# Optimization experiments

Hardware: AMD Instinct MI355X
Metric: run time of the kernel (lower is better)

Reference implementation:

```python
"""Hybrid decoder layer stack: parallel MoBA block-sparse attention and differential attention branches
merged by per-channel sigmoid gates, a squared-ReLU MLP channel mixer, sandwich RMSNorm around every
sub-layer, and gated per-layer input embeddings.

Inputs:  x (BATCH, SEQ, D_MODEL) float32 residual stream; p (DEPTH, BATCH, SEQ, 256) float32 per-layer inputs;
         per-layer parameters stacked along a leading DEPTH axis.
Output:  (BATCH, SEQ, D_MODEL) residual stream after DEPTH layers.
"""
import math
import jax, jax.numpy as jnp
from jax import lax
import numpy as np

D_MODEL = 2048
BATCH = 2
SEQ = 16384
DEPTH = 1

HEAD_DIM = 128
MOBA_HEADS = D_MODEL // (2 * HEAD_DIM)
MOBA_BLOCK = 256
MOBA_TOPK = 3
MOBA_Q_CHUNK = 64
DIFF_HEADS = D_MODEL // (4 * HEAD_DIM)
DIFF_V_DIM = 2 * HEAD_DIM
DIFF_Q_BLOCK = 128
ROT_DIM = HEAD_DIM // 4
ROPE_THETA = 500000.0
D_FF = 4 * D_MODEL
PLE_DIM = 256
NORM_EPS = 1e-6
MOBA_WIDTH = MOBA_HEADS * HEAD_DIM
DIFF_QK_WIDTH = DIFF_HEADS * 2 * HEAD_DIM
DIFF_V_WIDTH = DIFF_HEADS * DIFF_V_DIM
IN_WIDTH = 3 * MOBA_WIDTH + 2 * DIFF_QK_WIDTH + DIFF_V_WIDTH + 2 * D_MODEL


F32 = jnp.float32


def rmsnorm(x, g):
    xf = x.astype(F32)
    y = xf * lax.rsqrt(jnp.mean(xf * xf, axis=-1, keepdims=True) + NORM_EPS)
    return (y * g.astype(F32)).astype(x.dtype)


def partial_rope(x, pos_f):
    half = ROT_DIM // 2
    inv_freq = 1.0 / (ROPE_THETA ** (jnp.arange(half, dtype=F32) * 2.0 / ROT_DIM))
    ang = pos_f[:, None] * inv_freq[None, :]
    cos, sin = jnp.cos(ang), jnp.sin(ang)
    xf = x.astype(F32)
    x1 = xf[..., :half]
    x2 = xf[..., half:ROT_DIM]
    out = jnp.concatenate([x1 * cos - x2 * sin, x2 * cos + x1 * sin, xf[..., ROT_DIM:]], axis=-1)
    return out.astype(x.dtype)


def moba_attention(q, k, v):
    B, H, S, Dh = q.shape
    nb = -(-S // MOBA_BLOCK)
    topk = min(MOBA_TOPK, nb)
    pad = nb * MOBA_BLOCK - S
    k_p = jnp.pad(k, ((0, 0), (0, 0), (0, pad), (0, 0)))
    v_p = jnp.pad(v, ((0, 0), (0, 0), (0, pad), (0, 0)))
    k_blk = k_p.reshape(B, H, nb, MOBA_BLOCK, Dh)
    v_blk = v_p.reshape(B, H, nb, MOBA_BLOCK, Dh)
    k_mean = jnp.mean(k_blk.astype(F32), axis=3)
    nc = S // MOBA_Q_CHUNK
    q_ch = jnp.moveaxis(q.reshape(B, H, nc, MOBA_Q_CHUNK, Dh), 2, 0)
    bi = jnp.arange(B)[:, None, None, None]
    hi = jnp.arange(H)[None, :, None, None]
    blk_ids = jnp.arange(nb)
    scale = Dh ** -0.5

    def chunk(args):
        ci, qc = args
        q_start = ci * MOBA_Q_CHUNK
        cur = q_start // MOBA_BLOCK
        gate = jnp.einsum('bhqd,bhnd->bhqn', qc.astype(F32), k_mean)
        gate = jnp.where(blk_ids < cur, gate, -jnp.inf)
        _, idx = lax.top_k(gate, topk)
        valid = idx < cur
        k_sel = k_blk[bi, hi, idx]
        v_sel = v_blk[bi, hi, idx]
        s_sel = jnp.einsum('bhqd,bhqjkd->bhqjk', qc, k_sel).astype(F32) * scale
        s_sel = jnp.where(valid[..., None], s_sel, -jnp.inf)
        s_sel = s_sel.reshape(B, H, MOBA_Q_CHUNK, topk * MOBA_BLOCK)
        own0 = cur * MOBA_BLOCK
        k_own = lax.dynamic_slice_in_dim(k_p, own0, MOBA_BLOCK, axis=2)
        v_own = lax.dynamic_slice_in_dim(v_p, own0, MOBA_BLOCK, axis=2)
        s_own = jnp.einsum('bhqd,bhkd->bhqk', qc, k_own).astype(F32) * scale
        q_pos = q_start + jnp.arange(MOBA_Q_CHUNK)
        k_pos = own0 + jnp.arange(MOBA_BLOCK)
        s_own = jnp.where(k_pos[None, :] <= q_pos[:, None], s_own, -jnp.inf)
        probs = jax.nn.softmax(jnp.concatenate([s_sel, s_own], axis=-1), axis=-1).astype(v.dtype)
        p_sel = probs[..., :topk * MOBA_BLOCK].reshape(B, H, MOBA_Q_CHUNK, topk, MOBA_BLOCK)
        p_own = probs[..., topk * MOBA_BLOCK:]
        return (jnp.einsum('bhqjk,bhqjkd->bhqd', p_sel, v_sel)
                + jnp.einsum('bhqk,bhkd->bhqd', p_own, v_own))

    out = lax.map(chunk, (jnp.arange(nc), q_ch))
    return jnp.moveaxis(out, 0, 2).reshape(B, H, S, Dh)


def diff_attention(q, k, v, lam, sub_g, lambda_init):
    B, H, _, S, Dh = q.shape
    nq = S // DIFF_Q_BLOCK
    q_bl = jnp.moveaxis(q.reshape(B, H, 2, nq, DIFF_Q_BLOCK, Dh), 3, 0)
    k_pos = jnp.arange(S)
    scale = Dh ** -0.5

    def block(args):
        bidx, qb = args
        s = jnp.einsum('bhcqd,bhckd->bhcqk', qb, k).astype(F32) * scale
        q_pos = bidx * DIFF_Q_BLOCK + jnp.arange(DIFF_Q_BLOCK)
        s = jnp.where(k_pos[None, :] <= q_pos[:, None], s, -jnp.inf)
        pr = jax.nn.softmax(s, axis=-1)
        attn = (pr[:, :, 0] - lam * pr[:, :, 1]).astype(v.dtype)
        return jnp.einsum('bhqk,bhkd->bhqd', attn, v)

    out = lax.map(block, (jnp.arange(nq), q_bl))
    out = jnp.moveaxis(out, 0, 2).reshape(B, H, S, DIFF_V_DIM)
    return (rmsnorm(out, sub_g) * (1.0 - lambda_init)).astype(v.dtype)


def setup_inputs(seed: int = 0) -> dict:
    key = jax.random.key(seed)
    ks = jax.random.split(key, 24)
    n = lambda k_, shape, s: jax.random.normal(k_, shape, F32) * s
    gain = lambda k_, dim: 1.0 + 0.02 * jax.random.normal(k_, (DEPTH, dim), F32)
    return {
        "x": n(ks[0], (BATCH, SEQ, D_MODEL), 1.0),
        "p": n(ks[1], (DEPTH, BATCH, SEQ, PLE_DIM), 1.0),
        "w_in": n(ks[2], (DEPTH, D_MODEL, IN_WIDTH), D_MODEL ** -0.5),
        "w_br_moba": n(ks[3], (DEPTH, MOBA_WIDTH, D_MODEL), MOBA_WIDTH ** -0.5),
        "w_br_diff": n(ks[4], (DEPTH, DIFF_V_WIDTH, D_MODEL), DIFF_V_WIDTH ** -0.5),
        "w_out": n(ks[5], (DEPTH, D_MODEL, D_MODEL), D_MODEL ** -0.5),
        "lambda_q1": n(ks[6], (DEPTH, HEAD_DIM), 0.1),
        "lambda_k1": n(ks[7], (DEPTH, HEAD_DIM), 0.1),
        "lambda_q2": n(ks[8], (DEPTH, HEAD_DIM), 0.1),
        "lambda_k2": n(ks[9], (DEPTH, HEAD_DIM), 0.1),
        "diff_subln_g": gain(ks[10], DIFF_V_DIM),
        "g_mix_pre": gain(ks[11], D_MODEL),
        "g_mix_post": gain(ks[12], D_MODEL),
        "w_up": n(ks[13], (DEPTH, D_MODEL, D_FF), D_MODEL ** -0.5),
        "w_down": n(ks[14], (DEPTH, D_FF, D_MODEL), D_FF ** -0.5),
        "g_mlp_pre": gain(ks[15], D_MODEL),
        "g_mlp_post": gain(ks[16], D_MODEL),
        "w_ple_proj": n(ks[17], (DEPTH, PLE_DIM, D_MODEL), PLE_DIM ** -0.5),
        "w_ple_gate": n(ks[18], (DEPTH, D_MODEL, D_MODEL), D_MODEL ** -0.5),
        "g_ple_pre": gain(ks[19], D_MODEL),
        "g_ple_post": gain(ks[20], D_MODEL),
    }


def reference(x, p, w_in, w_br_moba, w_br_diff, w_out, lambda_q1, lambda_k1, lambda_q2, lambda_k2,
              diff_subln_g, g_mix_pre, g_mix_post, w_up, w_down, g_mlp_pre, g_mlp_post,
              w_ple_proj, w_ple_gate, g_ple_pre, g_ple_post):
    B, S, _ = x.shape
    pos_f = jnp.arange(S, dtype=F32)
    widths = [MOBA_WIDTH, MOBA_WIDTH, MOBA_WIDTH, DIFF_QK_WIDTH, DIFF_QK_WIDTH, DIFF_V_WIDTH, D_MODEL]
    split_points = [int(v) for v in np.cumsum(widths)]
    h = x
    for i in range(DEPTH):
        lambda_init = 0.8 - 0.6 * math.exp(-0.3 * i)
        u = rmsnorm(h, g_mix_pre[i])
        proj = u @ w_in[i]
        qa, ka, va, qb, kb, vb, ga, gb = jnp.split(proj, split_points, axis=-1)
        to_heads = lambda t: t.reshape(B, S, MOBA_HEADS, HEAD_DIM).transpose(0, 2, 1, 3)
        qa = partial_rope(to_heads(qa), pos_f)
        ka = partial_rope(to_heads(ka), pos_f)
        va = to_heads(va)
        oa = moba_attention(qa, ka, va)
        to_sub = lambda t: t.reshape(B, S, DIFF_HEADS, 2, HEAD_DIM).transpose(0, 2, 3, 1, 4)
        qb = partial_rope(to_sub(qb), pos_f)
        kb = partial_rope(to_sub(kb), pos_f)
        vb = vb.reshape(B, S, DIFF_HEADS, DIFF_V_DIM).transpose(0, 2, 1, 3)
        lam = (jnp.exp(jnp.sum(lambda_q1[i].astype(F32) * lambda_k1[i].astype(F32)))
               - jnp.exp(jnp.sum(lambda_q2[i].astype(F32) * lambda_k2[i].astype(F32)))
               + lambda_init)
        ob = diff_attention(qb, kb, vb, lam, diff_subln_g[i], lambda_init)
        ya = oa.transpose(0, 2, 1, 3).reshape(B, S, MOBA_WIDTH) @ w_br_moba[i]
        yb = ob.transpose(0, 2, 1, 3).reshape(B, S, DIFF_V_WIDTH) @ w_br_diff[i]
        mixed = jax.nn.sigmoid(ga) * ya + jax.nn.sigmoid(gb) * yb
        h = h + rmsnorm(mixed @ w_out[i], g_mix_post[i])
        u2 = rmsnorm(h, g_mlp_pre[i])
        ff = jnp.square(jax.nn.relu(u2 @ w_up[i])) @ w_down[i]
        h = h + rmsnorm(ff, g_mlp_post[i])
        gate = jax.nn.sigmoid(rmsnorm(h, g_ple_pre[i]) @ w_ple_gate[i])
        e = (p[i] @ w_ple_proj[i]) * gate
        h = h + rmsnorm(e, g_ple_post[i])
    return h
```

## Files before the change

### kernel.hip

```cpp
#include <hip/hip_runtime.h>
#include <hip/hip_bf16.h>
#include <cstdio>
#include <cstdint>
#include <cmath>
namespace pg8 {
#define PG8_LAS __attribute__((address_space(3)))
typedef unsigned short bf16_t;
typedef short bf16x8 __attribute__((ext_vector_type(8)));
typedef float f32x4 __attribute__((ext_vector_type(4)));
typedef unsigned u32x4 __attribute__((ext_vector_type(4)));
constexpr int BM = 256, BK = 64, HALF = 128, HTB = HALF * BK * 2  , STAGE_BYTES = 8 * HTB, NXCD = 8, WGM = 8;

__host__ __device__ __forceinline__ int lds_byte(int r, int c) { const int st = (r >> 4) * 2 + (c >> 5), rr = r & 15, cc = c & 31, ob = rr * 64 + cc * 2; return st * 1024 + (ob ^ (((ob >> 9) & 1) << 5)); }
__host__ __device__ __forceinline__ void stage_rc(int b, int& R, int& C) { const int st = b / 1024, sb = b % 1024, swz = sb ^ (((sb >> 9) & 1) << 5); R = (st >> 1) * 16 + swz / 64; C = (st & 1) * 32 + (swz % 64) / 2; }
__host__ __device__ __forceinline__ int perm32(int rho) { const int n = rho >> 4, i = rho & 15; return 8 * (i >> 2) + 4 * n + (i & 3); }

struct Unit { int pm, pn; };
struct Gemm { const bf16_t* A; const bf16_t* Bt; int M, N, K; };

struct StaticOrder {
    int nM, nN, nwg, G, c;
    __host__ __device__ void init(int M, int N, int G_, int c_) { nM = M / BM; nN = N / BM; nwg = nM * nN; G = G_; c = c_; }
    __host__ __device__ bool next(int i, Unit& u) const {
        const long L = (long)i * G + c; if (L >= nwg) return false;
// ... 202 lines not shown
    const float NEG = -__builtin_inff();
#pragma unroll
    for (int r = 0; r < 16; ++r) {
        const int c = (r & 3) + 8 * (r >> 2);
        if ((unsigned)(dq - c) >= W) p0[r] = NEG;
        if ((unsigned)(dq - c - 32) >= W) p1[r] = NEG;
    }
}
__device__ __forceinline__ void partialSM(f32x16& p0, f32x16& p1, float& m_reg, float& mn, float& alpha) {
    float pmax = p0[0]; for (int r = 1; r < 16; ++r) pmax = fmaxf(pmax, p0[r]); for (int r = 0; r < 16; ++r) pmax = fmaxf(pmax, p1[r]);
    { auto rr = __builtin_amdgcn_permlane32_swap(__float_as_uint(pmax), __float_as_uint(pmax), false, false);
      pmax = fmaxf(__uint_as_float(rr[0]), __uint_as_float(rr[1])); }
    constexpr float C2 = 1.4426950408889634f * SCALE;
    if (__builtin_expect(__all((pmax - m_reg) * SCALE <= THR), 1)) { mn = m_reg; alpha = 1.f; }
    else { mn = fmaxf(m_reg, pmax); alpha = __builtin_amdgcn_exp2f((m_reg - mn) * C2); m_reg = mn; }
    const float mnL = -mn * C2;
    for (int r = 0; r < 16; ++r) p0[r] = fmaf(p0[r], C2, mnL); for (int r = 0; r < 16; ++r) p1[r] = fmaf(p1[r], C2, mnL);
    for (int r = 0; r < 16; ++r) p0[r] = __builtin_amdgcn_exp2f(p0[r]);
}
__device__ __forceinline__ void finishSM(f32x16& p0, f32x16& p1, float alpha, float& l_reg, bf16x8& pa0, bf16x8& pa1, bf16x8& pa2, bf16x8& pa3) {
    for (int r = 0; r < 16; ++r) p1[r] = __builtin_amdgcn_exp2f(p1[r]);
    float ps = 0; for (int r = 0; r < 16; ++r) ps += p0[r]; for (int r = 0; r < 16; ++r) ps += p1[r];
    { auto rr = __builtin_amdgcn_permlane32_swap(__float_as_uint(ps), __float_as_uint(ps), false, false);
      ps = __uint_as_float(rr[0]) + __uint_as_float(rr[1]); }
    l_reg = l_reg * alpha + ps;
#define PK4(P, B_, OUT) do { unsigned a0 = cvtpk(P[B_+0], P[B_+1]), a1 = cvtpk(P[B_+2], P[B_+3]);                          \
        unsigned b0 = cvtpk(P[B_+4], P[B_+5]), b1 = cvtpk(P[B_+6], P[B_+7]);                                             \
        auto r0 = __builtin_amdgcn_permlane32_swap(a0, b0, false, false); auto r1 = __builtin_amdgcn_permlane32_swap(a1, b1, false, false); \
        u32x4 w = {r0[0], r1[0], r0[1], r1[1]}; OUT = *reinterpret_cast<bf16x8*>(&w); } while (0)
    PK4(p0, 0, pa0); PK4(p0, 8, pa1); PK4(p1, 0, pa2); PK4(p1, 8, pa3);
#undef PK4
}
template <int KB, bool SK>
__device__ __forceinline__ void qkt(f32x16& p0, f32x16& p1, const char* K_lds, int r32, int hi, const char* qlds, bool act) {
    if (SK && !act) { const float NEG = -__builtin_inff();
#pragma unroll
        for (int r = 0; r < 16; ++r) { p0[r] = NEG; p1[r] = NEG; } return; }
    p0 = f32x16{}; p1 = f32x16{};
    const char* kb[4];
#pragma unroll
    for (int dd = 0; dd < 4; ++dd) kb[dd] = K_lds + KB * SHM_K + KSWZ(r32, (dd * 16 + hi * 8) * 2);
#pragma unroll
    for (int d0 = 0; d0 < 8; ++d0) { const char* a = kb[d0 & 3] + (d0 >> 2) * 128;
        bf16x8 b0 = *reinterpret_cast<const bf16x8*>(a);
        bf16x8 b1 = *reinterpret_cast<const bf16x8*>(a + 32 * 256);
        const bf16x8 qf = *reinterpret_cast<const bf16x8*>(qlds + d0 * 1024);
        p0 = __builtin_amdgcn_mfma_f32_32x32x16_bf16(b0, qf, p0, 0, 0, 0);
        p1 = __builtin_amdgcn_mfma_f32_32x32x16_bf16(b1, qf, p1, 0, 0, 0); }
}
template <int VB, bool SK>
__device__ __forceinline__ void pv_tile(f32x16* o, int vb0, bf16x8 pa0, bf16x8 pa1, bf16x8 pa2, bf16x8 pa3, bool act) {
    if (SK && !act) return;
#define TRRD(dst, off) asm volatile("ds_read_b64_tr_b16 %0, %1 offset:%2" : "=&v"(dst) : "v"(vb0), "i"(off) : "memory")
#define PV_D0(d0) do { s16x4 l0, l1, l2, l3, h0, h1, h2, h3; constexpr int b_ = VB * SHM_V + v_rd_off(d0, 0, 0);     \
        TRRD(l0, b_); TRRD(h0, b_ + 2048); TRRD(l1, b_ + 4096); TRRD(h1, b_ + 6144); TRRD(l2, b_ + 8192); TRRD(h2, b_ + 10240); TRRD(l3, b_ + 12288); TRRD(h3, b_ + 14336); \
        asm volatile("s_waitcnt lgkmcnt(0)" ::: "memory"); SBAR();                 \
        o[d0] = __builtin_amdgcn_mfma_f32_32x32x16_bf16(pa0, (bf16x8){l0[0], l0[1], l0[2], l0[3], h0[0], h0[1], h0[2], h0[3]}, o[d0], 0, 0, 0);   \
        o[d0] = __builtin_amdgcn_mfma_f32_32x32x16_bf16(pa1, (bf16x8){l1[0], l1[1], l1[2], l1[3], h1[0], h1[1], h1[2], h1[3]}, o[d0], 0, 0, 0);   \
        o[d0] = __builtin_amdgcn_mfma_f32_32x32x16_bf16(pa2, (bf16x8){l2[0], l2[1], l2[2], l2[3], h2[0], h2[1], h2[2], h2[3]}, o[d0], 0, 0, 0);   \
        o[d0] = __builtin_amdgcn_mfma_f32_32x32x16_bf16(pa3, (bf16x8){l3[0], l3[1], l3[2], l3[3], h3[0], h3[1], h3[2], h3[3]}, o[d0], 0, 0, 0); } while (0)
    PV_D0(0); PV_D0(1); PV_D0(2); PV_D0(3);
#undef PV_D0
#undef TRRD
}

template <class TIn, class TOut> struct BlockRef { const TIn* Q; const TIn* K; const TIn* V; TOut* O; int P0; int ldo; const int* rows; const int* dst; float* stat; };
template <class TIn> struct Seam {
    bf16x8 qr[8];
    bf16x8 st_v0, st_v1, st_k0, st_k1; f32x4 sf0, sf1, sf2, sf3;
    f32x4 tq[16];
};
__device__ __forceinline__ int swa_jlo(int P0, int W) { const int lowk = P0 - W + 1; return lowk > 0 ? lowk / KVBLK : 0; }
#define ROW(p, k0, rr) ((p) + (size_t)((k0) + (rr)) * D + sc)
#define VMW() asm volatile("s_waitcnt vmcnt(0)" ::: "memory")
#define VMWN(n) asm volatile("s_waitcnt vmcnt(%0)" :: "i"(n) : "memory")
#define SLOAD_H(Kp, Vp, k0) do { S.st_v0 = load8<TIn>(ROW(Vp, k0, sr)); S.st_v1 = load8<TIn>(ROW(Vp, k0, 32 + sr));              \
                         S.st_k0 = load8<TIn>(ROW(Kp, k0, sr)); S.st_k1 = load8<TIn>(ROW(Kp, k0, 32 + sr)); } while (0)
#define SWRITE_HK(bf) do { *(bf16x8*)(K_lds + (bf) * SHM_K + kws) = S.st_k0; *(bf16x8*)(K_lds + (bf) * SHM_K + kws + 32 * 256) = S.st_k1; } while (0)
#define SWRITE_HV(bf) do { *(bf16x8*)(V_lds + (bf) * SHM_V + vst0) = S.st_v0; *(bf16x8*)(V_lds + (bf) * SHM_V + vst1) = S.st_v1; } while (0)
#define SWRITE_H(bf) do { SWRITE_HV(bf); SWRITE_HK(bf); } while (0)
#define SLOAD_F(p, k0) do { S.sf0 = *(const f32x4*)ROW(p, k0, sr); S.sf1 = *(const f32x4*)(ROW(p, k0, sr) + 4);                \
                            S.sf2 = *(const f32x4*)ROW(p, k0, 32 + sr); S.sf3 = *(const f32x4*)(ROW(p, k0, 32 + sr) + 4); } while (0)
#define SWRITE_KF(bf) do { *(bf16x8*)(K_lds + (bf) * SHM_K + kws) = pack8(S.sf0, S.sf1); *(bf16x8*)(K_lds + (bf) * SHM_K + kws + 32 * 256) = pack8(S.sf2, S.sf3); } while (0)
#define SWRITE_VF(bf) do { *(bf16x8*)(V_lds + (bf) * SHM_V + vst0) = pack8(S.sf0, S.sf1); *(bf16x8*)(V_lds + (bf) * SHM_V + vst1) = pack8(S.sf2, S.sf3); } while (0)
template <class TIn, class TOut>
__device__ __forceinline__ void causal_swa_prime(const BlockRef<TIn, TOut>& cur, int W, char* lds, Seam<TIn>& S) {
    constexpr bool F32 = same_t<TIn, float>::v;
    const int tid = threadIdx.x, wid = __builtin_amdgcn_readfirstlane(tid >> 6), lane = tid & 63, r32 = lane & 31, hi = lane >> 5;
    const int sr = tid >> 4, sc = (tid & 15) * 8, kws = KSWZ(sr, sc * 2); char* K_lds = lds + 2 * SHM_V;
    const int kb0 = swa_jlo(cur.P0, W) * KVBLK;
    { const size_t qrow_ = cur.rows ? (size_t)cur.rows[wid * QBLK + r32] : (size_t)(wid * QBLK + r32);
      for (int d0 = 0; d0 < 8; ++d0) S.qr[d0] = load8<TIn>(cur.Q + qrow_ * D + d0 * 16 + hi * 8); }
    if constexpr (F32) { SLOAD_F((const float*)cur.K, kb0); VMW(); SWRITE_KF(0); SBAR(); SLOAD_F((const float*)cur.V, kb0); }
    else { SLOAD_H(cur.K, cur.V, kb0); VMW(); SWRITE_HK(0); }
    __syncthreads();
}
template <class TIn, class TOut>
__device__ __forceinline__ void causal_swa_block(const BlockRef<TIn, TOut>& cur, const BlockRef<TIn, TOut>& nxt, int skv, int W, char* lds, Seam<TIn>& S) {
    constexpr bool F32 = same_t<TIn, float>::v;
    const int tid = threadIdx.x, wid = __builtin_amdgcn_readfirstlane(tid >> 6), lane = tid & 63, r32 = lane & 31, hi = lane >> 5;
    const int j_lo = swa_jlo(cur.P0, W);
    int j_hi = (cur.P0 + QB - 1) / KVBLK + 1; if (j_hi > skv / KVBLK) j_hi = skv / KVBLK;
    const int NT = j_hi - j_lo;
    const int kbn = swa_jlo(nxt.P0, W) * KVBLK;
    const int qlo = cur.P0 + wid * QBLK, qm = qlo + r32 - 4 * hi;
    char* V_lds = lds; char* K_lds = lds + 2 * SHM_V;
    float* ws = (float*)(lds + 2 * SHM_V + 2 * SHM_K) + wid * 64; float* li_l = ws, * al_l = ws + 32;
    float m_reg = -1e30f, l_reg = 0; f32x16 o[4] = {};
    const int sr = tid >> 4, sc = (tid & 15) * 8, vst0 = v_st(sr, sc), vst1 = v_st(32 + sr, sc), kws = KSWZ(sr, sc * 2);
    const int vb0 = (int)(uintptr_t)V_lds + v_rd_base(lane);
    const TIn* Kh = cur.K; const TIn* Vh = cur.V;
    char* qlds = lds + QLDS_OFF + wid * 8192 + lane * 16;
#pragma unroll
    for (int d0 = 0; d0 < 8; ++d0) *reinterpret_cast<bf16x8*>(qlds + d0 * 1024) = S.qr[d0];
#define RESC(a) do { if (__any((a) < 1.f)) { if (hi == 0) al_l[r32] = (a); asm volatile("s_waitcnt lgkmcnt(0)" ::: "memory");              \
                     for (int d_ = 0; d_ < 4; ++d_) for (int r = 0; r < 16; ++r) o[d_][r] *= al_l[crow(r, hi)]; } } while (0)
#define KBASE(t) ((j_lo + (t)) * KVBLK)
#define ACT(t) (KBASE(t) <= qlo + QBLK - 1 && KBASE(t) + KVBLK - 1 >= qlo - W + 1)
#define MASKT(P0_, P1_, t) do { const int kb_ = KBASE(t); if ((!SK || ACT(t)) && (kb_ + KVBLK - 1 > qlo || kb_ <= qlo + QBLK - 1 - W)) mask_tile(P0_, P1_, qm - kb_, (unsigned)W); } while (0)
    constexpr int NQL = F32 ? 16 : 8;
    constexpr bool SK = WSKIP && !F32;
#define SEAM_K0() do { VMWN(NQL); if constexpr (F32) { SWRITE_KF(0); SBAR(); SLOAD_F((const float*)nxt.V, kbn); } else { SWRITE_HK(0); } SBAR(); } while (0)
    f32x16 pA0, pA1, pB0, pB1; float mnA, mnB, alA, alB; bf16x8 pa0, pa1, pa2, pa3;
    if constexpr (F32) { VMW(); SWRITE_VF(0); SBAR(); } else { SWRITE_HV(0); SBAR(); }
    if (NT > 1) { if constexpr (F32) SLOAD_F((const float*)Kh, KBASE(1)); else SLOAD_H(Kh, Vh, KBASE(1)); }
    SBAR(); qkt<0, SK>(pA0, pA1, K_lds, r32, hi, qlds, ACT(0));
    if constexpr (F32) { if (NT > 1) { VMW(); SWRITE_KF(1); SBAR(); SLOAD_F((const float*)Vh, KBASE(1)); } }
    MASKT(pA0, pA1, 0); partialSM(pA0, pA1, m_reg, mnA, alA);
    if (NT > 1) { VMW(); if constexpr (F32) { SWRITE_VF(1); SBAR(); if (NT > 2) SLOAD_F((const float*)Kh, KBASE(2)); } else SWRITE_H(1); }
    __syncthreads();
#define HALF_STEP(PX0, PX1, mnX, alX, PY0, PY1, alY, t, KB, VB, SB) do {                                                      \
        SBAR(); qkt<KB, SK>(PX0, PX1, K_lds, r32, hi, qlds, ACT(t));                                             \
        finishSM(PY0, PY1, alY, l_reg, pa0, pa1, pa2, pa3); SBAR();                                                           \
        if ((t) + 1 < NT) { if constexpr (F32) { VMW(); SWRITE_KF(SB); SBAR(); SLOAD_F((const float*)Vh, KBASE((t) + 1)); }  \
                            else { SLOAD_H(Kh, Vh, KBASE((t) + 1)); } SBAR(); }                                               \
        pv_tile<VB, SK>(o, vb0, pa0, pa1, pa2, pa3, ACT((t) - 1)); MASKT(PX0, PX1, (t)); partialSM(PX0, PX1, m_reg, mnX, alX);                                        \
        __syncthreads();                                                                                                      \
        if ((t) + 1 < NT) { VMW(); if constexpr (F32) { SWRITE_VF(SB); SBAR(); if ((t) + 2 < NT) SLOAD_F((const float*)Kh, KBASE((t) + 2)); } \
                            else { SWRITE_H(SB); } }                                                                          \
        RESC(alX); __syncthreads(); } while (0)
    for (int t = 1; t + 1 < NT; t += 2) {
        HALF_STEP(pB0, pB1, mnB, alB, pA0, pA1, alA, t, 1, 0, 0);
        HALF_STEP(pA0, pA1, mnA, alA, pB0, pB1, alB, t + 1, 0, 1, 1);
    }
    const bool even = (NT & 1) == 0;
    if (even) { SBAR(); qkt<1, SK>(pB0, pB1, K_lds, r32, hi, qlds, ACT(NT - 1)); SBAR(); }
#define QROW(e) (nxt.Q + (size_t)(wid * QBLK + r32) * D + ((e) >> 1) * 16 + hi * 8 + ((e) & 1) * 4)
    if constexpr (F32) { SLOAD_F((const float*)nxt.K, kbn); SBAR();
#pragma unroll
        for (int e = 0; e < 8; ++e) S.tq[e] = *(const f32x4*)QROW(e); }
    else { const size_t qrown_ = nxt.rows ? (size_t)nxt.rows[wid * QBLK + r32] : (size_t)(wid * QBLK + r32);
        SLOAD_H(nxt.K, nxt.V, kbn); SBAR();
#pragma unroll
        for (int d0 = 0; d0 < 8; ++d0) S.qr[d0] = load8<TIn>(nxt.Q + qrown_ * D + d0 * 16 + hi * 8); }
    SBAR();
    finishSM(pA0, pA1, alA, l_reg, pa0, pa1, pa2, pa3); SBAR();
    if constexpr (F32) {
#pragma unroll
        for (int e = 8; e < 16; ++e) S.tq[e] = *(const f32x4*)QROW(e); SBAR(); }
#undef QROW
    pv_tile<0, SK>(o, vb0, pa0, pa1, pa2, pa3, ACT(even ? NT - 2 : NT - 1));
    if (even) { MASKT(pB0, pB1, NT - 1); partialSM(pB0, pB1, m_reg, mnB, alB); __syncthreads(); RESC(alB);
        finishSM(pB0, pB1, alB, l_reg, pa0, pa1, pa2, pa3); SBAR(); pv_tile<1, SK>(o, vb0, pa0, pa1, pa2, pa3, ACT(NT - 1)); }
    SBAR(); SEAM_K0();
    if (hi == 0) li_l[r32] = l_reg; asm volatile("s_waitcnt lgkmcnt(0)" ::: "memory");
    float rli[16];
#pragma unroll
    for (int r = 0; r < 16; ++r) rli[r] = __builtin_amdgcn_rcpf(li_l[crow(r, hi)]);
    if (cur.dst) {
        { const int dme_ = cur.dst[wid * QBLK + r32]; if (hi == 0 && dme_ >= 0) { float2 st_; st_.x = m_reg; st_.y = l_reg; *(float2*)(cur.stat + 2 * (size_t)dme_) = st_; } }
#pragma unroll
        for (int r = 0; r < 16; ++r) { const int di_ = cur.dst[wid * QBLK + crow(r, hi)];
#pragma unroll
            for (int d0 = 0; d0 < 4; ++d0) { const float v = o[d0][r] * rli[r]; const float vn = __shfl_xor(v, 1);
                if ((r32 & 1) == 0 && di_ >= 0) *(unsigned*)(cur.O + (size_t)di_ * 128 + d0 * 32 + r32) = cvtpk(v, vn); } }
    } else {
    int ld_ = cur.ldo; asm volatile("" : "+s"(ld_));
    TOut* Ow = cur.O + (size_t)(wid * QBLK) * ld_;
#pragma unroll
    for (int r = 0; r < 16; ++r) { const unsigned ro = (unsigned)crow(r, hi) * (unsigned)ld_ + (unsigned)r32;
#pragma unroll
        for (int d0 = 0; d0 < 4; ++d0) { const float v = o[d0][r] * rli[r];
            if constexpr (same_t<TOut, float>::v) { Ow[ro + d0 * 32] = v; }
            else { const float vn = __shfl_xor(v, 1);
                   if ((r32 & 1) == 0) *(unsigned*)(Ow + ro + d0 * 32) = cvtpk(v, vn); } } }
    }
    if constexpr (F32) {
#pragma unroll
        for (int d0 = 0; d0 < 8; ++d0) S.qr[d0] = pack8(S.tq[2 * d0], S.tq[2 * d0 + 1]); }
    __syncthreads();
#undef RESC
#undef KBASE
#undef ACT
#undef MASKT
#undef SEAM_K0
#undef HALF_STEP
}
#undef ROW
#undef VMW
#undef VMWN
#undef SLOAD_H
#undef SWRITE_HK
#undef SWRITE_HV
#undef SWRITE_H
#undef SLOAD_F
#undef SWRITE_KF
#undef SWRITE_VF

}
#include <hip/hip_cooperative_groups.h>
namespace cg = cooperative_groups;

constexpr int NWAVES = 8;
#ifndef MK_ONE_LAUNCH
#define MK_ONE_LAUNCH 1
#endif
constexpr int BATCH = 2, SEQ = 16384, T = BATCH * SEQ, DM = 2048, INW = 10240, DFF = 8192, PLE = 256;
constexpr int NH8 = 8;
constexpr float NORM_EPS = 1e-6f;
constexpr float LAMBDA_INIT = 0.2f;
constexpr int NPHASE = 19;

constexpr size_t MiB = 1u << 20;
constexpr size_t WS_ROPE = 1 * MiB;
constexpr size_t WS_KMEAN = 3 * MiB;
constexpr size_t WS_CNT = 0, WS_NBLK = 8192, WS_TAB = 65536;
constexpr size_t WS_BAR = 131072, WS_BAR_BYTES = 16384;
constexpr size_t WS_SEL = 4 * MiB;
constexpr int LSTR = 65536 + SEQ;
constexpr size_t WS_ROWL = 986 * MiB, WS_DSTL = 992 * MiB;
constexpr size_t WS_STATS = 1000 * MiB;
constexpr size_t WS_TOP = 1008 * MiB;
constexpr size_t WS_WIN = 8 * MiB, WS_WA = 48 * MiB, WS_WB = 52 * MiB, WS_WOUT = 56 * MiB, WS_WUP = 64 * MiB, WS_WDN = 96 * MiB, WS_WPG = 128 * MiB, WS_WPP = 136 * MiB;
constexpr size_t WS_PB = 138 * MiB;
constexpr size_t WS_XN = 154 * MiB;
constexpr size_t WS_OB = 154 * MiB;
constexpr size_t WS_QKV = 282 * MiB;
constexpr size_t SEC_ELEMS = (size_t)T * 1024;
constexpr size_t WS_SG = 666 * MiB;
constexpr size_t WS_OA = 922 * MiB;
constexpr size_t WS_MIX = 282 * MiB;
// ... 85 lines not shown
    }
};
struct EpiPle {
    static constexpr bool PERM = true, AFTER_DRAIN = false; static constexpr int MID_T = 32;
    bf16_t* O; bf16_t* Gp;
    __device__ __forceinline__ void mid(f32x4 (&acc)[2][2][4][2], const Unit& u, int wr, int wc, int fr, int fq) const {
        int row0 = u.pm * BM + wr * 64 + fr; const int col0 = u.pn * BM + wc * 32 + 8 * fq;
        asm volatile("" : "+v"(row0));
        bf16_t* gp = Gp + (size_t)row0 * 2048 + col0;
#pragma unroll
        for (int ai = 0; ai < 2; ++ai)
#pragma unroll
            for (int m = 0; m < 4; ++m) { const int rr = ai * HALF + m * 16;
#pragma unroll
                for (int bj = 0; bj < 2; ++bj) { f32x4& v0 = acc[ai][bj][m][0]; f32x4& v1 = acc[ai][bj][m][1];
                    u32x4 w; w.x = cvt_pk_bf16(sigmoidf_(v0[0]), sigmoidf_(v0[1])); w.y = cvt_pk_bf16(sigmoidf_(v0[2]), sigmoidf_(v0[3])); w.z = cvt_pk_bf16(sigmoidf_(v1[0]), sigmoidf_(v1[1])); w.w = cvt_pk_bf16(sigmoidf_(v1[2]), sigmoidf_(v1[3]));
                    *(u32x4*)(gp + rr * 2048 + bj * HALF) = w; v0 = (f32x4){0.f, 0.f, 0.f, 0.f}; v1 = (f32x4){0.f, 0.f, 0.f, 0.f}; } }
    }
    __device__ __forceinline__ void operator()(const f32x4 (&acc)[2][2][4][2], const Unit& u, int wr, int wc, int fr, int fq) const {
        int row0 = u.pm * BM + wr * 64 + fr; const int col0 = u.pn * BM + wc * 32 + 8 * fq;
        asm volatile("" : "+v"(row0));
        const bf16_t* gp = Gp + (size_t)row0 * 2048 + col0; bf16_t* op = O + (size_t)row0 * 2048 + col0;
#pragma unroll
        for (int ai = 0; ai < 2; ++ai)
#pragma unroll
            for (int m = 0; m < 4; ++m) { const int rr = ai * HALF + m * 16;
#pragma unroll
                for (int bj = 0; bj < 2; ++bj) { const u32x4 b = *(const u32x4*)(gp + rr * 2048 + bj * HALF); const f32x4 v0 = acc[ai][bj][m][0], v1 = acc[ai][bj][m][1];
                    u32x4 w; w.x = cvt_pk_bf16(v0[0] * bflo(b.x), v0[1] * bfhi(b.x)); w.y = cvt_pk_bf16(v0[2] * bflo(b.y), v0[3] * bfhi(b.y)); w.z = cvt_pk_bf16(v1[0] * bflo(b.z), v1[1] * bfhi(b.z)); w.w = cvt_pk_bf16(v1[2] * bflo(b.w), v1[3] * bfhi(b.w));
                    *(u32x4*)(op + rr * 2048 + bj * HALF) = w; } }
    }
};
struct EpiInProj {
    static constexpr bool PERM = true, AFTER_DRAIN = false;
    bf16_t* QKV; bf16_t* SG; const float* rope; float* km;
    __device__ __forceinline__ void operator()(const f32x4 (&acc)[2][2][4][2], const Unit& u, int wr, int wc, int fr, int fq) const {
        const int pn = u.pn, row0 = u.pm * BM + wr * 64 + fr;
        if (pn < 24) {
            const int sec = pn >> 2; const bool rot = (sec != 2) && (sec != 5) && (wc == 0);
            const int b = (u.pm * BM) / SEQ;
            const float sgn = (fq < 2) ? -1.f : 1.f;
            f32x4 ks[2][2] = {{(f32x4){0.f, 0.f, 0.f, 0.f}, (f32x4){0.f, 0.f, 0.f, 0.f}}, {(f32x4){0.f, 0.f, 0.f, 0.f}, (f32x4){0.f, 0.f, 0.f, 0.f}}};
#pragma unroll
            for (int ai = 0; ai < 2; ++ai)
#pragma unroll
                for (int m = 0; m < 4; ++m) { const int r = row0 + ai * HALF + m * 16, pos = r - b * SEQ;
                    f32x4 c0 = (f32x4){1.f, 1.f, 1.f, 1.f}, c1 = c0, s0 = (f32x4){0.f, 0.f, 0.f, 0.f}, s1 = s0;
                    if (rot) { const float* rp = rope + (size_t)pos * 32 + 8 * (fq & 1); c0 = *(const f32x4*)rp; c1 = *(const f32x4*)(rp + 4); s0 = *(const f32x4*)(rp + 16) * sgn; s1 = *(const f32x4*)(rp + 20) * sgn; }
#pragma unroll
                    for (int bj = 0; bj < 2; ++bj) { const int h8 = (pn & 3) * 2 + bj; f32x4 v0 = acc[ai][bj][m][0], v1 = acc[ai][bj][m][1];
                        if (rot) { f32x4 o0, o1;
#pragma unroll
                            for (int e = 0; e < 4; ++e) { o0[e] = __shfl_xor(v0[e], 32); o1[e] = __shfl_xor(v1[e], 32); }
                            v0 = v0 * c0 + o0 * s0; v1 = v1 * c1 + o1 * s1; }
                        if (sec == 1) { ks[bj][0] += v0; ks[bj][1] += v1; }
                        bf16_t* dst = QKV + (size_t)sec * SEC_ELEMS + ((size_t)(b * NH8 + h8) * SEQ + pos) * 128 + wc * 32 + 8 * fq;
                        u32x4 w; w.x = cvt_pk_bf16(v0[0], v0[1]); w.y = cvt_pk_bf16(v0[2], v0[3]); w.z = cvt_pk_bf16(v1[0], v1[1]); w.w = cvt_pk_bf16(v1[2], v1[3]);
                        *(u32x4*)dst = w; } }
            if (sec == 1) {
                const int blk = u.pm - b * (SEQ / 256);
#pragma unroll
                for (int bj = 0; bj < 2; ++bj)
#pragma unroll
                    for (int n = 0; n < 2; ++n)
#pragma unroll
                        for (int e = 0; e < 4; ++e) { float v = ks[bj][n][e]; v += __shfl_xor(v, 1); v += __shfl_xor(v, 2); v += __shfl_xor(v, 4); v += __shfl_xor(v, 8);
                            if (fr == 0) atomicAdd(km + ((size_t)((b * NH8 + (pn & 3) * 2 + bj) * 64 + blk)) * 128 + wc * 32 + 8 * fq + 4 * n + e, v * (1.0f / 256.0f)); }
            }
        } else {
            const int col0 = (pn - 24) * BM + wc * 32 + 8 * fq;
#pragma unroll
            for (int ai = 0; ai < 2; ++ai)
#pragma unroll
                for (int m = 0; m < 4; ++m) { bf16_t* rowp = SG + (size_t)(row0 + ai * HALF + m * 16) * 4096 + col0;
#pragma unroll
                    for (int bj = 0; bj < 2; ++bj) { const f32x4 v0 = acc[ai][bj][m][0], v1 = acc[ai][bj][m][1];
                        u32x4 w; w.x = cvt_pk_bf16(sigmoidf_(v0[0]), sigmoidf_(v0[1])); w.y = cvt_pk_bf16(sigmoidf_(v0[2]), sigmoidf_(v0[3])); w.z = cvt_pk_bf16(sigmoidf_(v1[0]), sigmoidf_(v1[1])); w.w = cvt_pk_bf16(sigmoidf_(v1[2]), sigmoidf_(v1[3]));
                        *(u32x4*)(rowp + bj * HALF) = w; } }
        }
    }
};
}

#define XB_TMO      128
#define XB_XCNT(j)  (256  + 64 * (j))
#define XB_XSUB(j)  (1280 + 64 * (j))
#define XB_XGEN(j)  (2304 + 64 * (j))
#define XB_TOP      3328
#define XB_TOPGEN   3392
#define XCD_BAR_WORDS 3456
#define XB_SPIN_CAP (1u << 18)

__device__ __forceinline__ unsigned xb_ld(unsigned* p)              { return __hip_atomic_load(p, __ATOMIC_RELAXED, __HIP_MEMORY_SCOPE_AGENT); }
__device__ __forceinline__ unsigned xb_add(unsigned* p, unsigned v) { return __hip_atomic_fetch_add(p, v, __ATOMIC_RELAXED, __HIP_MEMORY_SCOPE_AGENT); }
__device__ __forceinline__ unsigned xb_xcc_id() { return (unsigned)__builtin_amdgcn_s_getreg((3 << 11) | 20) & 0xFu; }
#define XB_SPIN(cond, bar) do { unsigned _sp = 0; while (cond) { __builtin_amdgcn_s_sleep(1); \
    if ((++_sp & 255u) == 0u) { if (xb_ld(&(bar)[XB_TMO])) break; if (_sp > XB_SPIN_CAP) { atomicAdd(&(bar)[XB_TMO], 1u); break; } } } } while (0)

struct XcdBarrier {
    unsigned* bar; unsigned x;
    volatile LAS unsigned* st;
};

__device__ __forceinline__ XcdBarrier xcd_barrier_post(unsigned* bar, volatile LAS unsigned* st) {
    XcdBarrier b; b.bar = bar; b.x = xb_xcc_id(); b.st = st;
    if (threadIdx.x == 0) (void)xb_add(&bar[XB_XCNT(b.x)], 1u);
    return b;
}
__device__ __forceinline__ void xcd_barrier_complete(unsigned* bar, unsigned x, unsigned& nloc, unsigned& nx) {
    const unsigned G = gridDim.x * gridDim.y * gridDim.z;
    unsigned sum, cnt, mine, sp = 0u;
// ... 232 lines not shown
        __syncthreads();
    }
    SEAM(3);
    if (IN(4)) {
        LAS int* cn = (LAS int*)L; LAS int* offs = cn + 64;
        int* ROWL = (int*)(ws + WS_ROWL); int* DSTL = (int*)(ws + WS_DSTL);
        for (int u = vcu; u < 16 * 64; u += G) {
            const int bh = u & 15, chunk = u >> 4;
            __syncthreads();
            if (tid < 64) cn[tid] = ((const int*)(ws + WS_CNT))[bh * 64 + tid];
            __syncthreads();
            if (tid == 0) { int a = 0; for (int j = 0; j < 64; ++j) { offs[j] = a; a += (cn[j] + 255) & ~255; } offs[64] = a; }
            __syncthreads();
            int* rl = ROWL + (size_t)bh * LSTR; int* dl = DSTL + (size_t)bh * LSTR;
            if (tid < 256) { const int row = chunk * 256 + tid; const int4 rec = ((const int4*)(ws + WS_SEL))[(size_t)bh * SEQ + row];
                const int j0 = rec.x & 255, j1 = (rec.x >> 8) & 255, j2 = (rec.x >> 16) & 255;
                if (j0 != 255) { const int gp = offs[j0] + rec.y; rl[gp] = row; dl[gp] = (bh * 4 + 0) * SEQ + row; }
                if (j1 != 255) { const int gp = offs[j1] + rec.z; rl[gp] = row; dl[gp] = (bh * 4 + 1) * SEQ + row; }
                if (j2 != 255) { const int gp = offs[j2] + rec.w; rl[gp] = row; dl[gp] = (bh * 4 + 2) * SEQ + row; }
                rl[65536 + row] = row; dl[65536 + row] = (bh * 4 + 3) * SEQ + row; }
            if (chunk == 0) {
                for (int idx = tid; idx < 64 * 256; idx += 512) { const int j = idx >> 8, c = cn[j], pos = c + (idx & 255);
                    if (pos < ((c + 255) & ~255)) { rl[offs[j] + pos] = 0; dl[offs[j] + pos] = -1; } }
                if (tid == 0) { int k = 0; int2* tab = (int2*)(ws + WS_TAB) + bh * 256;
                    for (int j = 0; j < 64; ++j) { const int nb = (cn[j] + 255) >> 8; for (int b_ = 0; b_ < nb; ++b_) { if (k < 256) { int2 t; t.x = j; t.y = offs[j] + 256 * b_; tab[k] = t; } ++k; } }
                    ((int*)(ws + WS_NBLK))[bh] = k < 256 ? k : 256; }
            }
        }
        __syncthreads();
    }
    SEAM(4);
    if (IN(5)) {
        const int* nblk = (const int*)(ws + WS_NBLK);
        int Lc = vcu; if (!moba_valid(Lc, nblk)) Lc = moba_next(Lc, G, nblk);
        if (Lc < MOBA_ITEMS) {
            ABlock cur = moba_ref(Lc, ws, out);
            swa::Seam<swa::bf16> S;
            swa::causal_swa_prime<swa::bf16, swa::bf16>(cur, SEQ, (char*)lds, S);
            for (;;) {
                const int Ln = moba_next(Lc, G, nblk); const bool last = Ln >= MOBA_ITEMS;
                ABlock nxt = cur; if (!last) nxt = moba_ref(Ln, ws, out);
                swa::causal_swa_block<swa::bf16, swa::bf16>(cur, nxt, 256, SEQ, (char*)lds, S);
                if (last) break;
                cur = nxt; Lc = Ln;
            }
        }
        __syncthreads();
    }
    SEAM(5);
    if (IN(6)) {
        const float2* stt = (const float2*)(ws + WS_STATS); const bf16* PART = (const bf16*)out; constexpr float C2 = 1.4426950408889634f * 0.08838834764831845f;
        for (int u0 = gw; u0 < 16 * SEQ; u0 += 4 * NGW) {
            float2 st[4][4]; unsigned pw[4][4];
#pragma unroll
            for (int k = 0; k < 4; ++k) { const int u = u0 + k * NGW, bh = u >> 14, row = u & (SEQ - 1);
#pragma unroll
                for (int s_ = 0; s_ < 4; ++s_) { const size_t di = (size_t)(bh * 4 + s_) * SEQ + row; st[k][s_] = stt[di]; pw[k][s_] = ntload((const unsigned*)(PART + di * 128 + lane * 2)); } }
#pragma unroll
            for (int k = 0; k < 4; ++k) { const int u = u0 + k * NGW, bh = u >> 14, row = u & (SEQ - 1);
                float M = -1e30f;
#pragma unroll
                for (int s_ = 0; s_ < 4; ++s_) if (st[k][s_].y > 0.f) M = fmaxf(M, st[k][s_].x);
                float a0 = 0.f, a1 = 0.f, den = 0.f;
#pragma unroll
                for (int s_ = 0; s_ < 4; ++s_) { const bool ok = st[k][s_].y > 0.f; const float w = ok ? st[k][s_].y * __builtin_amdgcn_exp2f((st[k][s_].x - M) * C2) : 0.f;
                    a0 += ok ? w * bflo(pw[k][s_]) : 0.f; a1 += ok ? w * bfhi(pw[k][s_]) : 0.f; den += w; }
                const float inv = 1.0f / den;
                *(unsigned*)(OAB + ((size_t)(bh >> 3) * SEQ + row) * 2048 + (bh & 7) * 128 + lane * 2) = pk2(a0 * inv, a1 * inv); } }
    }
    SEAM(6);
    if (IN(7)) {
        constexpr int NITEM = 32 * 32;
        int Lc = vcu;
        if (Lc < NITEM) {
            int head = Lc >> 5, xx = Lc & 31, pass = 0;
            ABlock cur = attn_ref(head, xx, ws, out);
            swa::Seam<swa::bf16> S;
            swa::causal_swa_prime<swa::bf16, swa::bf16>(cur, SEQ, (char*)lds, S);
            for (;;) {
// ... 108 lines not shown
```

Before: 7.847 ms.

## Add dedicated short MoBA block kernel and keep Q fragments in registers

Replaces the generic pipelined causal sliding-window loop used for MoBA's 256-row gathered blocks with a dedicated routine. The new routine loads all four K/V tiles into LDS at once, then runs the four QK/softmax/PV steps with Q held in registers instead of staged through LDS. The generic SWA path also drops its row-gather and scatter branches and reads Q from registers. Separately, the in-projection epilogue changes its RoPE layout to avoid cross-lane shuffles, writing narrower 8-byte stores instead of permuted 16-byte stores. This trades cross-item prefetch overlap for fewer LDS round trips and simpler control flow.

New measurement: 7.779 ms. About the same (-0.9%).

```diff
diff --git a/kernel.hip b/kernel.hip
--- a/kernel.hip
+++ b/kernel.hip
@@ -258,7 +258,7 @@
 #undef PK4
 }
 template <int KB, bool SK>
-__device__ __forceinline__ void qkt(f32x16& p0, f32x16& p1, const char* K_lds, int r32, int hi, const char* qlds, bool act) {
+__device__ __forceinline__ void qkt(f32x16& p0, f32x16& p1, const char* K_lds, int r32, int hi, const bf16x8* qr, bool act) {
     if (SK && !act) { const float NEG = -__builtin_inff();
 #pragma unroll
         for (int r = 0; r < 16; ++r) { p0[r] = NEG; p1[r] = NEG; } return; }
@@ -270,7 +270,7 @@
     for (int d0 = 0; d0 < 8; ++d0) { const char* a = kb[d0 & 3] + (d0 >> 2) * 128;
         bf16x8 b0 = *reinterpret_cast<const bf16x8*>(a);
         bf16x8 b1 = *reinterpret_cast<const bf16x8*>(a + 32 * 256);
-        const bf16x8 qf = *reinterpret_cast<const bf16x8*>(qlds + d0 * 1024);
+        const bf16x8 qf = qr[d0];
         p0 = __builtin_amdgcn_mfma_f32_32x32x16_bf16(b0, qf, p0, 0, 0, 0);
         p1 = __builtin_amdgcn_mfma_f32_32x32x16_bf16(b1, qf, p1, 0, 0, 0); }
 }
@@ -297,7 +297,7 @@
     f32x4 tq[16];
 };
 __device__ __forceinline__ int swa_jlo(int P0, int W) { const int lowk = P0 - W + 1; return lowk > 0 ? lowk / KVBLK : 0; }
-#define ROW(p, k0, rr) ((p) + (size_t)((k0) + (rr)) * D + sc)
+#define ROW(p, k0, rr) ((p) + (unsigned)(((k0) + (rr)) * D + sc))
 #define VMW() asm volatile("s_waitcnt vmcnt(0)" ::: "memory")
 #define VMWN(n) asm volatile("s_waitcnt vmcnt(%0)" :: "i"(n) : "memory")
 #define SLOAD_H(Kp, Vp, k0) do { S.st_v0 = load8<TIn>(ROW(Vp, k0, sr)); S.st_v1 = load8<TIn>(ROW(Vp, k0, 32 + sr));              \
@@ -315,8 +315,7 @@
     const int tid = threadIdx.x, wid = __builtin_amdgcn_readfirstlane(tid >> 6), lane = tid & 63, r32 = lane & 31, hi = lane >> 5;
     const int sr = tid >> 4, sc = (tid & 15) * 8, kws = KSWZ(sr, sc * 2); char* K_lds = lds + 2 * SHM_V;
     const int kb0 = swa_jlo(cur.P0, W) * KVBLK;
-    { const size_t qrow_ = cur.rows ? (size_t)cur.rows[wid * QBLK + r32] : (size_t)(wid * QBLK + r32);
-      for (int d0 = 0; d0 < 8; ++d0) S.qr[d0] = load8<TIn>(cur.Q + qrow_ * D + d0 * 16 + hi * 8); }
+    for (int d0 = 0; d0 < 8; ++d0) S.qr[d0] = load8<TIn>(cur.Q + (size_t)(wid * QBLK + r32) * D + d0 * 16 + hi * 8);
     if constexpr (F32) { SLOAD_F((const float*)cur.K, kb0); VMW(); SWRITE_KF(0); SBAR(); SLOAD_F((const float*)cur.V, kb0); }
     else { SLOAD_H(cur.K, cur.V, kb0); VMW(); SWRITE_HK(0); }
     __syncthreads();
@@ -336,9 +335,6 @@
     const int sr = tid >> 4, sc = (tid & 15) * 8, vst0 = v_st(sr, sc), vst1 = v_st(32 + sr, sc), kws = KSWZ(sr, sc * 2);
     const int vb0 = (int)(uintptr_t)V_lds + v_rd_base(lane);
     const TIn* Kh = cur.K; const TIn* Vh = cur.V;
-    char* qlds = lds + QLDS_OFF + wid * 8192 + lane * 16;
-#pragma unroll
-    for (int d0 = 0; d0 < 8; ++d0) *reinterpret_cast<bf16x8*>(qlds + d0 * 1024) = S.qr[d0];
 #define RESC(a) do { if (__any((a) < 1.f)) { if (hi == 0) al_l[r32] = (a); asm volatile("s_waitcnt lgkmcnt(0)" ::: "memory");              \
                      for (int d_ = 0; d_ < 4; ++d_) for (int r = 0; r < 16; ++r) o[d_][r] *= al_l[crow(r, hi)]; } } while (0)
 #define KBASE(t) ((j_lo + (t)) * KVBLK)
@@ -350,13 +346,13 @@
     f32x16 pA0, pA1, pB0, pB1; float mnA, mnB, alA, alB; bf16x8 pa0, pa1, pa2, pa3;
     if constexpr (F32) { VMW(); SWRITE_VF(0); SBAR(); } else { SWRITE_HV(0); SBAR(); }
     if (NT > 1) { if constexpr (F32) SLOAD_F((const float*)Kh, KBASE(1)); else SLOAD_H(Kh, Vh, KBASE(1)); }
-    SBAR(); qkt<0, SK>(pA0, pA1, K_lds, r32, hi, qlds, ACT(0));
+    SBAR(); qkt<0, SK>(pA0, pA1, K_lds, r32, hi, S.qr, ACT(0));
     if constexpr (F32) { if (NT > 1) { VMW(); SWRITE_KF(1); SBAR(); SLOAD_F((const float*)Vh, KBASE(1)); } }
     MASKT(pA0, pA1, 0); partialSM(pA0, pA1, m_reg, mnA, alA);
     if (NT > 1) { VMW(); if constexpr (F32) { SWRITE_VF(1); SBAR(); if (NT > 2) SLOAD_F((const float*)Kh, KBASE(2)); } else SWRITE_H(1); }
     __syncthreads();
 #define HALF_STEP(PX0, PX1, mnX, alX, PY0, PY1, alY, t, KB, VB, SB) do {                                                      \
-        SBAR(); qkt<KB, SK>(PX0, PX1, K_lds, r32, hi, qlds, ACT(t));                                             \
+        SBAR(); qkt<KB, SK>(PX0, PX1, K_lds, r32, hi, S.qr, ACT(t));                                             \
         finishSM(PY0, PY1, alY, l_reg, pa0, pa1, pa2, pa3); SBAR();                                                           \
         if ((t) + 1 < NT) { if constexpr (F32) { VMW(); SWRITE_KF(SB); SBAR(); SLOAD_F((const float*)Vh, KBASE((t) + 1)); }  \
                             else { SLOAD_H(Kh, Vh, KBASE((t) + 1)); } SBAR(); }                                               \
@@ -370,12 +366,12 @@
         HALF_STEP(pA0, pA1, mnA, alA, pB0, pB1, alB, t + 1, 0, 1, 1);
     }
     const bool even = (NT & 1) == 0;
-    if (even) { SBAR(); qkt<1, SK>(pB0, pB1, K_lds, r32, hi, qlds, ACT(NT - 1)); SBAR(); }
+    if (even) { SBAR(); qkt<1, SK>(pB0, pB1, K_lds, r32, hi, S.qr, ACT(NT - 1)); SBAR(); }
 #define QROW(e) (nxt.Q + (size_t)(wid * QBLK + r32) * D + ((e) >> 1) * 16 + hi * 8 + ((e) & 1) * 4)
     if constexpr (F32) { SLOAD_F((const float*)nxt.K, kbn); SBAR();
 #pragma unroll
         for (int e = 0; e < 8; ++e) S.tq[e] = *(const f32x4*)QROW(e); }
-    else { const size_t qrown_ = nxt.rows ? (size_t)nxt.rows[wid * QBLK + r32] : (size_t)(wid * QBLK + r32);
+    else { const size_t qrown_ = (size_t)(wid * QBLK + r32);
         SLOAD_H(nxt.K, nxt.V, kbn); SBAR();
 #pragma unroll
         for (int d0 = 0; d0 < 8; ++d0) S.qr[d0] = load8<TIn>(nxt.Q + qrown_ * D + d0 * 16 + hi * 8); }
@@ -393,14 +389,7 @@
     float rli[16];
 #pragma unroll
     for (int r = 0; r < 16; ++r) rli[r] = __builtin_amdgcn_rcpf(li_l[crow(r, hi)]);
-    if (cur.dst) {
-        { const int dme_ = cur.dst[wid * QBLK + r32]; if (hi == 0 && dme_ >= 0) { float2 st_; st_.x = m_reg; st_.y = l_reg; *(float2*)(cur.stat + 2 * (size_t)dme_) = st_; } }
-#pragma unroll
-        for (int r = 0; r < 16; ++r) { const int di_ = cur.dst[wid * QBLK + crow(r, hi)];
-#pragma unroll
-            for (int d0 = 0; d0 < 4; ++d0) { const float v = o[d0][r] * rli[r]; const float vn = __shfl_xor(v, 1);
-                if ((r32 & 1) == 0 && di_ >= 0) *(unsigned*)(cur.O + (size_t)di_ * 128 + d0 * 32 + r32) = cvtpk(v, vn); } }
-    } else {
+    {
     int ld_ = cur.ldo; asm volatile("" : "+s"(ld_));
     TOut* Ow = cur.O + (size_t)(wid * QBLK) * ld_;
 #pragma unroll
@@ -433,6 +422,61 @@
 #undef SWRITE_KF
 #undef SWRITE_VF
 
+
+template <int KB>
+__device__ __forceinline__ void qkt_r(f32x16& p0, f32x16& p1, const char* K_lds, int r32, int hi, const bf16x8* qr) {
+    p0 = f32x16{}; p1 = f32x16{};
+    const char* kb[4];
+#pragma unroll
+    for (int dd = 0; dd < 4; ++dd) kb[dd] = K_lds + KB * SHM_K + KSWZ(r32, (dd * 16 + hi * 8) * 2);
+#pragma unroll
+    for (int d0 = 0; d0 < 8; ++d0) { const char* a = kb[d0 & 3] + (d0 >> 2) * 128;
+        bf16x8 b0 = *reinterpret_cast<const bf16x8*>(a);
+        bf16x8 b1 = *reinterpret_cast<const bf16x8*>(a + 32 * 256);
+        p0 = __builtin_amdgcn_mfma_f32_32x32x16_bf16(b0, qr[d0], p0, 0, 0, 0);
+        p1 = __builtin_amdgcn_mfma_f32_32x32x16_bf16(b1, qr[d0], p1, 0, 0, 0); }
+}
+constexpr int MOBA_LDS_BYTES = 4 * SHM_V + 4 * SHM_K + NW * 64 * 4;
+__device__ __forceinline__ void moba_block(const BlockRef<bf16, bf16>& cur, char* lds) {
+    const int tid = threadIdx.x, wid = __builtin_amdgcn_readfirstlane(tid >> 6), lane = tid & 63, r32 = lane & 31, hi = lane >> 5;
+    char* V_lds = lds; char* K_lds = lds + 4 * SHM_V;
+    float* wsc = (float*)(lds + 4 * SHM_V + 4 * SHM_K) + wid * 64; float* li_l = wsc, * al_l = wsc + 32;
+    const int sr = tid >> 4, sc = (tid & 15) * 8, vst0 = v_st(sr, sc), vst1 = v_st(32 + sr, sc), kws = KSWZ(sr, sc * 2);
+    const int vb0 = (int)(uintptr_t)V_lds + v_rd_base(lane);
+    bf16x8 qr[8];
+    { const size_t qrow = (size_t)cur.rows[wid * QBLK + r32];
+#pragma unroll
+      for (int d0 = 0; d0 < 8; ++d0) qr[d0] = load8<bf16>(cur.Q + qrow * D + d0 * 16 + hi * 8); }
+    bf16x8 sk0[4], sk1[4], sv0[4], sv1[4];
+#pragma unroll
+    for (int t = 0; t < 4; ++t) { const bf16* kp = cur.K + (size_t)(t * KVBLK + sr) * D + sc; const bf16* vp = cur.V + (size_t)(t * KVBLK + sr) * D + sc;
+        sk0[t] = load8<bf16>(kp); sk1[t] = load8<bf16>(kp + 32 * D); sv0[t] = load8<bf16>(vp); sv1[t] = load8<bf16>(vp + 32 * D); }
+    __syncthreads();
+#pragma unroll
+    for (int t = 0; t < 4; ++t) { *(bf16x8*)(K_lds + t * SHM_K + kws) = sk0[t]; *(bf16x8*)(K_lds + t * SHM_K + kws + 32 * 256) = sk1[t];
+        *(bf16x8*)(V_lds + t * SHM_V + vst0) = sv0[t]; *(bf16x8*)(V_lds + t * SHM_V + vst1) = sv1[t]; }
+    __syncthreads();
+    float m_reg = -1e30f, l_reg = 0; f32x16 o[4] = {};
+    const bool causal = cur.P0 == 0; const int qlo = wid * QBLK, qm = qlo + r32 - 4 * hi;
+    f32x16 p0, p1; float mn, al; bf16x8 pa0, pa1, pa2, pa3;
+#define RESCM(a) do { if (__any((a) < 1.f)) { if (hi == 0) al_l[r32] = (a); asm volatile("s_waitcnt lgkmcnt(0)" ::: "memory");              \
+                      for (int d_ = 0; d_ < 4; ++d_) for (int r = 0; r < 16; ++r) o[d_][r] *= al_l[crow(r, hi)]; } } while (0)
+#define MT(t) do { SBAR(); qkt_r<t>(p0, p1, K_lds, r32, hi, qr); if (causal && (t) * KVBLK + KVBLK - 1 > qlo) mask_tile(p0, p1, qm - (t) * KVBLK, 1u << 30);   \
+        partialSM(p0, p1, m_reg, mn, al); RESCM(al); finishSM(p0, p1, al, l_reg, pa0, pa1, pa2, pa3); SBAR(); pv_tile<t, false>(o, vb0, pa0, pa1, pa2, pa3, true); } while (0)
+    MT(0); MT(1); MT(2); MT(3);
+#undef MT
+#undef RESCM
+    if (hi == 0) li_l[r32] = l_reg; asm volatile("s_waitcnt lgkmcnt(0)" ::: "memory");
+    float rli[16];
+#pragma unroll
+    for (int r = 0; r < 16; ++r) rli[r] = __builtin_amdgcn_rcpf(li_l[crow(r, hi)]);
+    { const int dme_ = cur.dst[wid * QBLK + r32]; if (hi == 0 && dme_ >= 0) { float2 st_; st_.x = m_reg; st_.y = l_reg; *(float2*)(cur.stat + 2 * (size_t)dme_) = st_; } }
+#pragma unroll
+    for (int r = 0; r < 16; ++r) { const int di_ = cur.dst[wid * QBLK + crow(r, hi)];
+#pragma unroll
+        for (int d0 = 0; d0 < 4; ++d0) { const float v = o[d0][r] * rli[r]; const float vn = __shfl_xor(v, 1);
+            if ((r32 & 1) == 0 && di_ >= 0) *(unsigned*)(cur.O + (size_t)di_ * 128 + d0 * 32 + r32) = cvtpk(v, vn); } }
+}
 }
 #include <hip/hip_cooperative_groups.h>
 namespace cg = cooperative_groups;
@@ -584,31 +628,28 @@
     }
 };
 struct EpiInProj {
-    static constexpr bool PERM = true, AFTER_DRAIN = false;
+    static constexpr bool PERM = false, AFTER_DRAIN = false;
     bf16_t* QKV; bf16_t* SG; const float* rope; float* km;
     __device__ __forceinline__ void operator()(const f32x4 (&acc)[2][2][4][2], const Unit& u, int wr, int wc, int fr, int fq) const {
+        typedef unsigned u32x2 __attribute__((ext_vector_type(2)));
         const int pn = u.pn, row0 = u.pm * BM + wr * 64 + fr;
         if (pn < 24) {
             const int sec = pn >> 2; const bool rot = (sec != 2) && (sec != 5) && (wc == 0);
             const int b = (u.pm * BM) / SEQ;
-            const float sgn = (fq < 2) ? -1.f : 1.f;
             f32x4 ks[2][2] = {{(f32x4){0.f, 0.f, 0.f, 0.f}, (f32x4){0.f, 0.f, 0.f, 0.f}}, {(f32x4){0.f, 0.f, 0.f, 0.f}, (f32x4){0.f, 0.f, 0.f, 0.f}}};
 #pragma unroll
             for (int ai = 0; ai < 2; ++ai)
 #pragma unroll
                 for (int m = 0; m < 4; ++m) { const int r = row0 + ai * HALF + m * 16, pos = r - b * SEQ;
-                    f32x4 c0 = (f32x4){1.f, 1.f, 1.f, 1.f}, c1 = c0, s0 = (f32x4){0.f, 0.f, 0.f, 0.f}, s1 = s0;
-                    if (rot) { const float* rp = rope + (size_t)pos * 32 + 8 * (fq & 1); c0 = *(const f32x4*)rp; c1 = *(const f32x4*)(rp + 4); s0 = *(const f32x4*)(rp + 16) * sgn; s1 = *(const f32x4*)(rp + 20) * sgn; }
+                    f32x4 cs = (f32x4){1.f, 1.f, 1.f, 1.f}, sn = (f32x4){0.f, 0.f, 0.f, 0.f};
+                    if (rot) { cs = *(const f32x4*)(rope + (size_t)pos * 32 + 4 * fq); sn = *(const f32x4*)(rope + (size_t)pos * 32 + 16 + 4 * fq); }
 #pragma unroll
                     for (int bj = 0; bj < 2; ++bj) { const int h8 = (pn & 3) * 2 + bj; f32x4 v0 = acc[ai][bj][m][0], v1 = acc[ai][bj][m][1];
-                        if (rot) { f32x4 o0, o1;
-#pragma unroll
-                            for (int e = 0; e < 4; ++e) { o0[e] = __shfl_xor(v0[e], 32); o1[e] = __shfl_xor(v1[e], 32); }
-                            v0 = v0 * c0 + o0 * s0; v1 = v1 * c1 + o1 * s1; }
+                        if (rot) { const f32x4 a = v0 * cs - v1 * sn, bb = v1 * cs + v0 * sn; v0 = a; v1 = bb; }
                         if (sec == 1) { ks[bj][0] += v0; ks[bj][1] += v1; }
-                        bf16_t* dst = QKV + (size_t)sec * SEC_ELEMS + ((size_t)(b * NH8 + h8) * SEQ + pos) * 128 + wc * 32 + 8 * fq;
-                        u32x4 w; w.x = cvt_pk_bf16(v0[0], v0[1]); w.y = cvt_pk_bf16(v0[2], v0[3]); w.z = cvt_pk_bf16(v1[0], v1[1]); w.w = cvt_pk_bf16(v1[2], v1[3]);
-                        *(u32x4*)dst = w; } }
+                        bf16_t* dst = QKV + (size_t)sec * SEC_ELEMS + ((size_t)(b * NH8 + h8) * SEQ + pos) * 128 + wc * 32 + 4 * fq;
+                        u32x2 w0, w1; w0.x = cvt_pk_bf16(v0[0], v0[1]); w0.y = cvt_pk_bf16(v0[2], v0[3]); w1.x = cvt_pk_bf16(v1[0], v1[1]); w1.y = cvt_pk_bf16(v1[2], v1[3]);
+                        *(u32x2*)dst = w0; *(u32x2*)(dst + 16) = w1; } }
             if (sec == 1) {
                 const int blk = u.pm - b * (SEQ / 256);
 #pragma unroll
@@ -617,18 +658,19 @@
                     for (int n = 0; n < 2; ++n)
 #pragma unroll
                         for (int e = 0; e < 4; ++e) { float v = ks[bj][n][e]; v += __shfl_xor(v, 1); v += __shfl_xor(v, 2); v += __shfl_xor(v, 4); v += __shfl_xor(v, 8);
-                            if (fr == 0) atomicAdd(km + ((size_t)((b * NH8 + (pn & 3) * 2 + bj) * 64 + blk)) * 128 + wc * 32 + 8 * fq + 4 * n + e, v * (1.0f / 256.0f)); }
+                            if (fr == 0) atomicAdd(km + ((size_t)((b * NH8 + (pn & 3) * 2 + bj) * 64 + blk)) * 128 + wc * 32 + n * 16 + 4 * fq + e, v * (1.0f / 256.0f)); }
             }
         } else {
-            const int col0 = (pn - 24) * BM + wc * 32 + 8 * fq;
+            const int col0 = (pn - 24) * BM + wc * 32 + 4 * fq;
 #pragma unroll
             for (int ai = 0; ai < 2; ++ai)
 #pragma unroll
                 for (int m = 0; m < 4; ++m) { bf16_t* rowp = SG + (size_t)(row0 + ai * HALF + m * 16) * 4096 + col0;
 #pragma unroll
-                    for (int bj = 0; bj < 2; ++bj) { const f32x4 v0 = acc[ai][bj][m][0], v1 = acc[ai][bj][m][1];
-                        u32x4 w; w.x = cvt_pk_bf16(sigmoidf_(v0[0]), sigmoidf_(v0[1])); w.y = cvt_pk_bf16(sigmoidf_(v0[2]), sigmoidf_(v0[3])); w.z = cvt_pk_bf16(sigmoidf_(v1[0]), sigmoidf_(v1[1])); w.w = cvt_pk_bf16(sigmoidf_(v1[2]), sigmoidf_(v1[3]));
-                        *(u32x4*)(rowp + bj * HALF) = w; } }
+                    for (int bj = 0; bj < 2; ++bj)
+#pragma unroll
+                        for (int n = 0; n < 2; ++n) { const f32x4 v = acc[ai][bj][m][n]; u32x2 w; w.x = cvt_pk_bf16(sigmoidf_(v[0]), sigmoidf_(v[1])); w.y = cvt_pk_bf16(sigmoidf_(v[2]), sigmoidf_(v[3]));
+                            *(u32x2*)(rowp + bj * HALF + n * 16) = w; } }
         }
     }
 };
@@ -927,19 +969,9 @@
     SEAM(4);
     if (IN(5)) {
         const int* nblk = (const int*)(ws + WS_NBLK);
+        static_assert(swa::MOBA_LDS_BYTES <= LDS_BYTES - 64, "MoBA short-block LDS");
         int Lc = vcu; if (!moba_valid(Lc, nblk)) Lc = moba_next(Lc, G, nblk);
-        if (Lc < MOBA_ITEMS) {
-            ABlock cur = moba_ref(Lc, ws, out);
-            swa::Seam<swa::bf16> S;
-            swa::causal_swa_prime<swa::bf16, swa::bf16>(cur, SEQ, (char*)lds, S);
-            for (;;) {
-                const int Ln = moba_next(Lc, G, nblk); const bool last = Ln >= MOBA_ITEMS;
-                ABlock nxt = cur; if (!last) nxt = moba_ref(Ln, ws, out);
-                swa::causal_swa_block<swa::bf16, swa::bf16>(cur, nxt, 256, SEQ, (char*)lds, S);
-                if (last) break;
-                cur = nxt; Lc = Ln;
-            }
-        }
+        for (; Lc < MOBA_ITEMS; Lc = moba_next(Lc, G, nblk)) { const ABlock cur = moba_ref(Lc, ws, out); swa::moba_block(cur, (char*)lds); }
         __syncthreads();
     }
     SEAM(5);
```
